# Performance work log

Hardware: AMD Instinct MI355X
Metric: run time of the kernel (lower is better)

Reference implementation:

```python
import math
import jax, jax.numpy as jnp
from jax import lax
import numpy as np

D_MODEL = 1024
BATCH = 32
SEQ = 256
DEPTH = 2
DEC_BATCH = 4
DEC_SEQ = 4096
PAST_LEN = 512

GRID_W = 64
N_MIXERS = 4
GROUP_WIDTH = D_MODEL // N_MIXERS
HEAD_DIM = 64
N_HEADS = GROUP_WIDTH // HEAD_DIM
WIN_KV_HEADS = 2
WIN_GROUPS = N_HEADS // WIN_KV_HEADS
WINDOW = 128
WIN_BLOCK = 128
Q_BLOCK = 128
DIFF_DIM = HEAD_DIM // 2
REC_CHUNK = 16
FFN_HIDDEN = ((8 * D_MODEL // 3 + 255) // 256) * 256
ROPE_BASE = 10000.0
EPS = 1e-6
MASK_VALUE = -1e30
SPLIT_SIZES = ((GROUP_WIDTH,) * 4
               + (GROUP_WIDTH, WIN_KV_HEADS * HEAD_DIM, WIN_KV_HEADS * HEAD_DIM)
               + (GROUP_WIDTH,) * 3
               + (GROUP_WIDTH,) * 5)
IN_WIDTH = sum(SPLIT_SIZES)
SPLIT_POINTS = tuple(int(s) for s in np.cumsum(SPLIT_SIZES)[:-1])


F32 = jnp.float32


def rmsnorm(x, g):
    xf = x.astype(F32)
    y = xf * lax.rsqrt(jnp.mean(xf * xf, axis=-1, keepdims=True) + EPS)
    return (y * g.astype(F32)).astype(x.dtype)


def rope_axis(x, pos):
    half = x.shape[-1] // 2
    inv = ROPE_BASE ** (-jnp.arange(half, dtype=F32) / half)
    ang = pos.astype(F32)[:, None] * inv[None, :]
    cos, sin = jnp.cos(ang), jnp.sin(ang)
    xf = x.astype(F32)
    x1, x2 = xf[..., :half], xf[..., half:]
    return jnp.concatenate([x1 * cos - x2 * sin, x2 * cos + x1 * sin], axis=-1).astype(x.dtype)


def rope_2d(x, row, col):
    d = x.shape[-1] // 2
    return jnp.concatenate([rope_axis(x[..., :d], row), rope_axis(x[..., d:], col)], axis=-1)


def grid_positions(n_tokens):
    n_rows = n_tokens // GRID_W
    row = jnp.repeat(jnp.arange(n_rows), GRID_W)
    col = jnp.tile(jnp.arange(GRID_W), n_rows)
    return row, col


def split_heads(x, n):
    b, l, _ = x.shape
    return x.reshape(b, l, n, -1).transpose(0, 2, 1, 3)


def merge_heads(x):
    b, n, l, d = x.shape
    return x.transpose(0, 2, 1, 3).reshape(b, l, n * d)


def chunk_recurrence(q, k, v, log_f, s0):
    b, h, l, dk = q.shape
    dv = v.shape[-1]
    n = l // REC_CHUNK
    shp = lambda a: a.astype(F32).reshape(b, h, n, REC_CHUNK, a.shape[-1])
    qc, kc, vc, lf = shp(q), shp(k), shp(v), shp(log_f)
    cum = jnp.cumsum(lf, axis=3)
    last = cum[:, :, :, -1:, :]
    causal = jnp.tril(jnp.ones((REC_CHUNK, REC_CHUNK), bool))[:, :, None]
    rel = cum[:, :, :, :, None, :] - cum[:, :, :, None, :, :]
    decay = jnp.where(causal, jnp.exp(jnp.where(causal, rel, 0.0)), 0.0)
    attn = jnp.einsum('bhntd,bhnsd,bhntsd->bhnts', qc, kc, decay)
    o_intra = jnp.einsum('bhnts,bhnsv->bhntv', attn, vc)
    u = jnp.einsum('bhnsd,bhnsv->bhndv', kc * jnp.exp(last - cum), vc)
    dec = jnp.exp(last[:, :, :, 0])

    def step(s, inp):
        d_n, u_n = inp
        return d_n[..., None] * s + u_n, s

    s_fin, s_in = lax.scan(step, s0.astype(F32), (jnp.moveaxis(dec, 2, 0), jnp.moveaxis(u, 2, 0)))
    s_in = jnp.moveaxis(s_in, 0, 2)
    o_inter = jnp.einsum('bhntd,bhndv->bhntv', qc * jnp.exp(cum), s_in)
    o = (o_intra + o_inter).reshape(b, h, l, dv).astype(v.dtype)
    return o, s_fin.astype(v.dtype)


def bidir_recurrence(q, k_f, k_b, v, lf_f, lf_b, s0_f, s0_b):
    flip = lambda a: jnp.flip(a, axis=2)
    o_f, s_f = chunk_recurrence(q, k_f, v, lf_f, s0_f)
    o_b, s_b = chunk_recurrence(flip(q), flip(k_b), flip(v), flip(lf_b), s0_b)
    return o_f + flip(o_b), jnp.stack([s_f, s_b], axis=1)


def block_attention(q, k, v, sink=None):
    b, hk, g, lq, d = q.shape
    nb = lq // Q_BLOCK
    qb = jnp.moveaxis(q.reshape(b, hk, g, nb, Q_BLOCK, d), 3, 0)
    kf = k.astype(F32)
    scale = d ** -0.5

    def attend(qi):
        s = jnp.einsum('bhgqd,bhkd->bhgqk', qi.astype(F32), kf) * scale
        if sink is not None:
            s_sink = jnp.broadcast_to(sink.astype(F32)[None, :, :, None, None], s.shape[:-1] + (1,))
            p = jax.nn.softmax(jnp.concatenate([s_sink, s], axis=-1), axis=-1)[..., 1:]
        else:
            p = jax.nn.softmax(s, axis=-1)
        return jnp.einsum('bhgqk,bhkv->bhgqv', p.astype(v.dtype), v)

    o = lax.map(attend, qb)
    return jnp.moveaxis(o, 0, 3).reshape(b, hk, g, lq, v.shape[-1])


def window_attention(q, k, v, k_ctx, v_ctx, sink):
    b, hk, g, l, d = q.shape
    nb = l // WIN_BLOCK
    pad = ((0, 0), (0, 0), (WIN_BLOCK, WIN_BLOCK), (0, 0))

    def bands(a):
        ap = jnp.pad(a, pad).reshape(b, hk, nb + 2, WIN_BLOCK, a.shape[-1])
        return jnp.concatenate([ap[:, :, :-2], ap[:, :, 1:-1], ap[:, :, 2:]], axis=3)

    kb, vb = bands(k), bands(v)
    qb = q.reshape(b, hk, g, nb, WIN_BLOCK, d).astype(F32)
    scale = d ** -0.5
    s_loc = jnp.einsum('bhgnqd,bhnkd->bhgnqk', qb, kb.astype(F32)) * scale
    q_pos = jnp.arange(l).reshape(nb, WIN_BLOCK)
    k_pos = (jnp.arange(nb)[:, None] - 1) * WIN_BLOCK + jnp.arange(3 * WIN_BLOCK)[None, :]
    valid = ((k_pos[:, None, :] >= 0) & (k_pos[:, None, :] < l)
             & (jnp.abs(q_pos[:, :, None] - k_pos[:, None, :]) <= WINDOW))
    s_loc = jnp.where(valid, s_loc, MASK_VALUE)
    s_ctx = jnp.einsum('bhgnqd,bhkd->bhgnqk', qb, k_ctx.astype(F32)) * scale
    s_sink = jnp.broadcast_to(sink.astype(F32)[None, :, :, None, None, None], s_loc.shape[:-1] + (1,))
    probs = jax.nn.softmax(jnp.concatenate([s_sink, s_loc, s_ctx], axis=-1), axis=-1)
    n_loc = 3 * WIN_BLOCK
    p_loc = jnp.where(valid, probs[..., 1:1 + n_loc], 0.0).astype(v.dtype)
    p_ctx = probs[..., 1 + n_loc:].astype(v.dtype)
    o = (jnp.einsum('bhgnqk,bhnkv->bhgnqv', p_loc, vb)
         + jnp.einsum('bhgnqk,bhkv->bhgnqv', p_ctx, v_ctx.astype(v.dtype)))
    return o.reshape(b, hk, g, l, -1)


def hgrn_gate(z, lb):
    lbh = lb.astype(F32).reshape(N_HEADS, 1, HEAD_DIM)
    zf = z.astype(F32)
    f = lbh + (1.0 - lbh) * jax.nn.sigmoid(zf)
    log_f = jnp.log(jnp.maximum(f, 1e-30))
    k = (1.0 - lbh) * jax.nn.sigmoid(-zf)
    return log_f, k


def token_mixing(h, p, lam_init, lb, ctx, pos):
    b, l, _ = h.shape
    latent = ctx is not None
    (rq, rk, rv, rg, wq, wk, wv, dq, dk, dv, hq, hzf, hzb, hi, hg) = jnp.split(
        h @ p['w_in'], SPLIT_POINTS, axis=-1)

    rq = split_heads(rq, N_HEADS)
    rk = split_heads(rk, N_HEADS) * (HEAD_DIM ** -0.5)
    rv = split_heads(rv, N_HEADS)
    if latent:
        rq, rk = rope_2d(rq, *pos), rope_2d(rk, *pos)
    log_gamma = -jnp.exp(p['ret_decay'].astype(F32))
    lg_f = jnp.broadcast_to(log_gamma[0][None, :, None, None], rq.shape)
    lg_b = jnp.broadcast_to(log_gamma[1][None, :, None, None], rq.shape)
    s0 = ctx['ret'] if latent else jnp.zeros((b, 2, N_HEADS, HEAD_DIM, HEAD_DIM), F32)
    o_ret, st_ret = bidir_recurrence(rq, rk, rk, rv, lg_f, lg_b, s0[:, 0], s0[:, 1])
    o_ret = merge_heads(rmsnorm(o_ret, p['ret_norm'].reshape(N_HEADS, 1, HEAD_DIM))) * jax.nn.silu(rg)

    wq = rmsnorm(split_heads(wq, N_HEADS), p['win_qn'])
    wk = rmsnorm(split_heads(wk, WIN_KV_HEADS), p['win_kn'])
    wv = split_heads(wv, WIN_KV_HEADS)
    sink = p['win_sink'].reshape(WIN_KV_HEADS, WIN_GROUPS)
    if latent:
        wq, wk = rope_2d(wq, *pos), rope_2d(wk, *pos)
        o_win = window_attention(wq.reshape(b, WIN_KV_HEADS, WIN_GROUPS, l, HEAD_DIM), wk, wv,
                                 ctx['win_k'], ctx['win_v'], sink)
    else:
        o_win = block_attention(wq.reshape(b, WIN_KV_HEADS, WIN_GROUPS, l, HEAD_DIM), wk, wv, sink)
    o_win = merge_heads(o_win.reshape(b, N_HEADS, l, HEAD_DIM))

    dq = rmsnorm(dq.reshape(b, l, N_HEADS, 2, DIFF_DIM).transpose(0, 2, 3, 1, 4), p['diff_qn'])
    dk = rmsnorm(dk.reshape(b, l, N_HEADS, 2, DIFF_DIM).transpose(0, 2, 3, 1, 4), p['diff_kn'])
    dv = split_heads(dv, N_HEADS)
    if latent:
        dq, dk = rope_2d(dq, *pos), rope_2d(dk, *pos)
        keys = jnp.concatenate([dk, ctx['diff_k'].astype(dk.dtype)], axis=3)
        vals = jnp.concatenate([dv, ctx['diff_v'].astype(dv.dtype)], axis=2)
    else:
        keys, vals = dk, dv
    o1 = block_attention(dq[:, :, 0:1], keys[:, :, 0], vals)
    o2 = block_attention(dq[:, :, 1:2], keys[:, :, 1], vals)
    lq1, lk1, lq2, lk2 = p['diff_lambda'].astype(F32)
    lam = jnp.exp(jnp.sum(lq1 * lk1)) - jnp.exp(jnp.sum(lq2 * lk2)) + lam_init
    o_diff = (o1[:, :, 0].astype(F32) - lam * o2[:, :, 0].astype(F32)).astype(h.dtype)
    o_diff = merge_heads(rmsnorm(o_diff, p['diff_norm'].reshape(N_HEADS, 1, HEAD_DIM))) * (1.0 - lam_init)

    hq = split_heads(hq, N_HEADS)
    hi = split_heads(hi, N_HEADS)
    lf_f, k_f = hgrn_gate(split_heads(hzf, N_HEADS), lb[0])
    lf_b, k_b = hgrn_gate(split_heads(hzb, N_HEADS), lb[1])
    s0 = ctx['hgrn'] if latent else jnp.zeros((b, 2, N_HEADS, HEAD_DIM, HEAD_DIM), F32)
    o_h, st_h = bidir_recurrence(hq, k_f, k_b, hi, lf_f, lf_b, s0[:, 0], s0[:, 1])
    o_h = merge_heads(rmsnorm(o_h, p['hgrn_norm'].reshape(N_HEADS, 1, HEAD_DIM))) * jax.nn.silu(hg)

    out = jnp.concatenate([o_ret, o_win, o_diff, o_h], axis=-1) @ p['w_out']
    new = None if latent else dict(ret=st_ret, win_k=wk, win_v=wv, diff_k=dk, diff_v=dv, hgrn=st_h)
    return out, new


def trunk_layer(x, cond, p, lam_init, lb, ctx, pos):
    mod = (jax.nn.silu(cond) @ p['w_ada'] + p['b_ada']).reshape(cond.shape[0], 6, 1, D_MODEL)
    sh1, sc1, g1, sh2, sc2, g2 = [mod[:, i] for i in range(6)]
    h = rmsnorm(x, p['norm1']) * (1.0 + sc1) + sh1
    mix, new = token_mixing(h, p, lam_init, lb, ctx, pos)
# ... rest of the reference not shown
```

## Files before the change

### kernel.hip

```cpp
#include <hip/hip_runtime.h>
#include <hip/hip_cooperative_groups.h>
#include <cstdio>
namespace cg = cooperative_groups;

typedef unsigned short u16;
typedef __attribute__((ext_vector_type(8))) short bf16x8;
typedef __attribute__((ext_vector_type(4))) short s16x4;
typedef __attribute__((ext_vector_type(4))) float f32x4;
#define DI __device__ __forceinline__
#define MFMA(a, b, c) __builtin_amdgcn_mfma_f32_16x16x32_bf16((a), (b), (c), 0, 0, 0)

constexpr int NPT = 8192;
constexpr int GT = 12288;
constexpr int NGROUP = 2;
constexpr int PW = 2176;
constexpr int NCH = GT / 64;
constexpr float EPS = 1e-6f;
constexpr float LOG2E = 1.4426950408889634f;

constexpr int PC_RQ = 0, PC_RK = 256, PC_RG = 512, PC_WQ = 768, PC_WK = 1024, PC_DQ = 1152, PC_DK = 1408, PC_HQ = 1664, PC_HG = 1920;
constexpr int VH_RET = 0, VH_WIN = 4, VH_DIFF = 6, VH_HGRN = 10;

constexpr size_t OFF_MOD = 16384;
constexpr size_t OFF_ROPEA = OFF_MOD + 2 * 5 * 6144 * 4;
// ... 600 lines not shown
  const u16* VT = (const u16*)(P.ws + OFF_VT);
  const float* LF = (const float*)(P.ws + OFF_LF);
  u16* sV = (u16*)smem; float* sCf = (float*)(smem + 9216); float* sCb = (float*)(smem + 26624); u16* sKf = (u16*)(smem + 44032); u16* sKb = (u16*)(smem + 53248);
  const int ltok0 = chunk * 64;
  const int vh = (stream == 0 ? VH_RET : VH_HGRN) + h;
  __syncthreads();
#pragma unroll
  for (int i = 0; i < 2; ++i) { const int c = tid + 256 * i; const int dv = c >> 3, ch = c & 7; *(uint4*)((char*)sV + dv * 144 + ch * 16) = *(const uint4*)(VT + (size_t)(vh * 64 + dv) * GT + ltok0 + ch * 8); }
  if (stream == 0) {
    const float lgf = -__expf(P.ret_decay[(l * 2 + 0) * 4 + h]), lgb = -__expf(P.ret_decay[(l * 2 + 1) * 4 + h]);
#pragma unroll
    for (int i = 0; i < 16; ++i) { const int e = tid + 256 * i; const int s = e >> 6, d = e & 63; sCf[s * 68 + d] = (float)(s + 1) * lgf; sCb[s * 68 + d] = (float)(s + 1) * lgb; }
    __syncthreads();
  } else {
#pragma unroll
    for (int i = 0; i < 4; ++i) {
      const int c = tid + 256 * i; const int s = c >> 4, d4 = (c & 15) * 4;
      *(float4*)(sCf + s * 68 + d4) = *(const float4*)(LF + ((size_t)0 * GT + ltok0 + s) * 256 + h * 64 + d4);
      *(float4*)(sCb + s * 68 + d4) = *(const float4*)(LF + ((size_t)1 * GT + ltok0 + s) * 256 + h * 64 + d4);
    }
    __syncthreads();
    const int d = tid & 63, part = tid >> 6;
    float af = 0.f, ab = 0.f;
#pragma unroll
    for (int i = 0; i < 16; ++i) { const int s = part * 16 + i; af += sCf[s * 68 + d]; sCf[s * 68 + d] = af; ab += sCb[s * 68 + d]; sCb[s * 68 + d] = ab; }
    __syncthreads();
    float of = 0.f, ob = 0.f;
    for (int p = 0; p < part; ++p) { of += sCf[(p * 16 + 15) * 68 + d]; ob += sCb[(p * 16 + 15) * 68 + d]; }
    __syncthreads();
#pragma unroll
    for (int i = 0; i < 16; ++i) { const int s = part * 16 + i; sCf[s * 68 + d] += of; sCb[s * 68 + d] += ob; }
    __syncthreads();
  }
  {
    const int s = tid & 63, db = (tid >> 6) * 16;
    const u16* kp = Pb + (size_t)(ltok0 + s) * PW + PC_RK + h * 64 + db;
#pragma unroll
    for (int i = 0; i < 16; ++i) {
      const int d = db + i;
      const float cf = sCf[s * 68 + d], cfp = s > 0 ? sCf[(s - 1) * 68 + d] : 0.f, lastf = sCf[63 * 68 + d];
      const float cbv = sCb[s * 68 + d], cbp = s > 0 ? sCb[(s - 1) * 68 + d] : 0.f;
      float kf, kb;
      if (stream == 0) { kf = bf2f(kp[i]); kb = kf; } else { kf = 1.f - __expf(cf - cfp); kb = 1.f - __expf(cbv - cbp); }
      sKf[d * 72 + s] = f2bf(kf * __expf(lastf - cf));
      sKb[d * 72 + s] = f2bf(kb * __expf(cbp));
    }
  }
  __syncthreads();
  float* ST = (float*)(P.ws + OFF_ST); float* DEC = (float*)(P.ws + OFF_DEC);
#pragma unroll
  for (int dir = 0; dir < 2; ++dir) {
    const u16* sK = dir ? sKb : sKf;
    float* dst = ST + ((size_t)((stream * NCH + chunk) * 2 + dir) * 4 + h) * 4096;
#pragma unroll
    for (int nt = 0; nt < 4; ++nt) {
      f32x4 acc = (f32x4){0.f, 0.f, 0.f, 0.f};
#pragma unroll
      for (int ks = 0; ks < 2; ++ks) {
        bf16x8 a = *(const bf16x8*)((const char*)sV + (16 * w + fr) * 144 + (ks * 4 + fq) * 16);
        bf16x8 bb = *(const bf16x8*)((const char*)sK + (nt * 16 + fr) * 144 + (ks * 4 + fq) * 16);
        acc = MFMA(a, bb, acc);
      }
#pragma unroll
      for (int r = 0; r < 4; ++r) dst[(16 * w + fq * 4 + r) * 64 + nt * 16 + fr] = acc[r];
    }
  }
  if (tid < 128) {
    const int dir = tid >> 6, d = tid & 63;
    DEC[((size_t)((stream * NCH + chunk) * 2 + dir) * 4 + h) * 64 + d] = __expf((dir ? sCb : sCf)[63 * 68 + d]);
  }
}

DI void scan_phase(const Params& P, int l, int g) {
  const int tid = get_tid();
  const int nseq = (g == 0) ? 33 : 3;
  float* ST = (float*)(P.ws + OFF_ST); const float* DEC = (const float*)(P.ws + OFF_DEC);
  for (int it = blockIdx.x; it < nseq * 256; it += gridDim.x) {
    const int sl = it >> 8, r = it & 255;
    const int stream = r >> 7, dir = (r >> 6) & 1, h = (r >> 4) & 3, slice = r & 15;
    const int e = slice * 256 + tid; const int dv = e >> 6, dk = e & 63;
    int chunk0, nch, b; bool samp;
    if (g == 0) { if (sl < 32) { samp = false; b = sl; chunk0 = sl * 4; nch = 4; } else { samp = true; b = 0; chunk0 = 128; nch = 64; } }
    else { samp = true; b = 1 + sl; chunk0 = sl * 64; nch = 64; }
    float s = 0.f;
    if (samp) { const float* s0 = (stream == 0 ? P.state_ret : P.state_hgrn); s = s0[((size_t)((b * 2 + l) * 2 + dir) * 4 + h) * 4096 + dk * 64 + dv]; }
    for (int c0 = 0; c0 < nch; c0 += 4) {
      float u[4], d[4]; size_t idx[4];
#pragma unroll
      for (int q = 0; q < 4; ++q) {
        const int ci = c0 + q; const int c = dir == 0 ? chunk0 + ci : chunk0 + nch - 1 - ci;
        const size_t base = (size_t)((stream * NCH + c) * 2 + dir) * 4 + h;
        idx[q] = base * 4096 + e; u[q] = ST[idx[q]]; d[q] = DEC[base * 64 + dk];
      }
#pragma unroll
      for (int q = 0; q < 4; ++q) { ST[idx[q]] = s; s = d[q] * s + u[q]; }
    }
    if (!samp) { float* so = P.out + (stream == 0 ? O_SRET : O_SHG); so[((size_t)((b * 2 + l) * 2 + dir) * 4 + h) * 4096 + dk * 64 + dv] = s; }
  }
}

DI void gla_out_item(const Params& P, int l, int g, int stream, int chunk, int h, char* smem) {
  const int tid = get_tid(), lane = tid & 63, w = tid >> 6, fr = lane & 15, fq = lane >> 4;
  const u16* Pb = (const u16*)(P.ws + OFF_PB);
  const u16* VT = (const u16*)(P.ws + OFF_VT);
  const float* LF = (const float*)(P.ws + OFF_LF);
  const float* ST = (const float*)(P.ws + OFF_ST);
  u16* MIX = (u16*)(P.ws + OFF_HB);
  char* sQ = smem; char* sK = smem + 8192; float* sC = (float*)(smem + 16384); char* sV = smem + 33792; char* sS = smem + 43008;
  const int ltok0 = chunk * 64;
  const int qcol = (stream == 0 ? PC_RQ : PC_HQ) + h * 64, gcol = (stream == 0 ? PC_RG : PC_HG) + h * 64;
  const int vh = (stream == 0 ? VH_RET : VH_HGRN) + h;
  f32x4 of[4];
#pragma unroll
  for (int i = 0; i < 4; ++i) of[i] = (f32x4){0.f, 0.f, 0.f, 0.f};
#pragma unroll 1
  for (int pass = 0; pass < 2; ++pass) {
    __syncthreads();
#pragma unroll
    for (int i = 0; i < 2; ++i) {
      const int c = tid + 256 * i; const int row = c >> 3, ch = c & 7;
      const int tok = pass ? ltok0 + 63 - row : ltok0 + row;
      *(uint4*)(sQ + row * 128 + ((ch ^ (row & 7)) * 16)) = *(const uint4*)(Pb + (size_t)tok * PW + qcol + ch * 8);
      if (stream == 0) *(uint4*)(sK + row * 128 + ((ch ^ (row & 7)) * 16)) = *(const uint4*)(Pb + (size_t)tok * PW + PC_RK + h * 64 + ch * 8);
      uint4 vv = *(const uint4*)(VT + (size_t)(vh * 64 + row) * GT + ltok0 + ch * 8);
      if (pass) {
        uint4 t;
        t.x = (vv.w >> 16) | (vv.w << 16); t.y = (vv.z >> 16) | (vv.z << 16); t.z = (vv.y >> 16) | (vv.y << 16); t.w = (vv.x >> 16) | (vv.x << 16);
        *(uint4*)(sV + row * 144 + (7 - ch) * 16) = t;
      } else *(uint4*)(sV + row * 144 + ch * 16) = vv;
    }
    {
      const int dv = tid >> 2, part = tid & 3;
      const float* sp = ST + ((size_t)((stream * NCH + chunk) * 2 + pass) * 4 + h) * 4096 + dv * 64 + part * 16;
      float t[16];
#pragma unroll
      for (int i = 0; i < 4; ++i) { float4 f = *(const float4*)(sp + 4 * i); t[4 * i] = f.x; t[4 * i + 1] = f.y; t[4 * i + 2] = f.z; t[4 * i + 3] = f.w; }
#pragma unroll
      for (int hh = 0; hh < 2; ++hh) {
        uint4 o4; o4.x = pack2(t[8 * hh], t[8 * hh + 1]); o4.y = pack2(t[8 * hh + 2], t[8 * hh + 3]); o4.z = pack2(t[8 * hh + 4], t[8 * hh + 5]); o4.w = pack2(t[8 * hh + 6], t[8 * hh + 7]);
        const int ch = part * 2 + hh;
        *(uint4*)(sS + dv * 128 + ((ch ^ (dv & 7)) * 16)) = o4;
      }
    }
    if (stream == 0) {
      const float lg = -__expf(P.ret_decay[(l * 2 + pass) * 4 + h]);
#pragma unroll
      for (int i = 0; i < 16; ++i) { const int e = tid + 256 * i; const int s = e >> 6, d = e & 63; sC[s * 68 + d] = (float)(s + 1) * lg; }
      __syncthreads();
    } else {
#pragma unroll
      for (int i = 0; i < 4; ++i) {
        const int c = tid + 256 * i; const int row = c >> 4, d4 = (c & 15) * 4;
        const int tok = pass ? ltok0 + 63 - row : ltok0 + row;
        *(float4*)(sC + row * 68 + d4) = *(const float4*)(LF + ((size_t)pass * GT + tok) * 256 + h * 64 + d4);
      }
      __syncthreads();
      {
        const int row = tid >> 2, part = tid & 3;
        float t[16];
#pragma unroll
        for (int i = 0; i < 16; ++i) t[i] = 1.f - __expf(sC[row * 68 + part * 16 + i]);
#pragma unroll
        for (int hh = 0; hh < 2; ++hh) {
          uint4 o4; o4.x = pack2(t[8 * hh], t[8 * hh + 1]); o4.y = pack2(t[8 * hh + 2], t[8 * hh + 3]); o4.z = pack2(t[8 * hh + 4], t[8 * hh + 5]); o4.w = pack2(t[8 * hh + 6], t[8 * hh + 7]);
          const int ch = part * 2 + hh;
          *(uint4*)(sK + row * 128 + ((ch ^ (row & 7)) * 16)) = o4;
        }
      }
      __syncthreads();
      const int d = tid & 63, part = tid >> 6;
      float a = 0.f;
#pragma unroll
      for (int i = 0; i < 16; ++i) { const int s = part * 16 + i; a += sC[s * 68 + d]; sC[s * 68 + d] = a; }
      __syncthreads();
      float off = 0.f;
      for (int p = 0; p < part; ++p) off += sC[(p * 16 + 15) * 68 + d];
      __syncthreads();
#pragma unroll
      for (int i = 0; i < 16; ++i) { const int s = part * 16 + i; sC[s * 68 + d] += off; }
      __syncthreads();
    }
    const int j = pass ? 3 - w : w;
    const int rowq = 16 * j + fr;
    bf16x8 qB[2], qI[2];
    float cj[2][8];
#pragma unroll
    for (int ks = 0; ks < 2; ++ks) {
      const int d0 = ks * 32 + fq * 8;
      bf16x8 q8 = *(const bf16x8*)(sQ + rowq * 128 + (((ks * 4 + fq) ^ (rowq & 7)) * 16));
      float4 c0 = *(const float4*)(sC + rowq * 68 + d0), c1 = *(const float4*)(sC + rowq * 68 + d0 + 4);
      float cq[8] = {c0.x, c0.y, c0.z, c0.w, c1.x, c1.y, c1.z, c1.w};
      if (j > 0) {
        float4 j0 = *(const float4*)(sC + (16 * j - 1) * 68 + d0), j1 = *(const float4*)(sC + (16 * j - 1) * 68 + d0 + 4);
        cj[ks][0] = j0.x; cj[ks][1] = j0.y; cj[ks][2] = j0.z; cj[ks][3] = j0.w; cj[ks][4] = j1.x; cj[ks][5] = j1.y; cj[ks][6] = j1.z; cj[ks][7] = j1.w;
      } else {
#pragma unroll
        for (int e = 0; e < 8; ++e) cj[ks][e] = 0.f;
      }
      union { bf16x8 v; unsigned u[4]; } ub, ui;
#pragma unroll
      for (int e = 0; e < 4; ++e) {
        float q0 = bf2f((u16)q8[2 * e]), q1 = bf2f((u16)q8[2 * e + 1]);
        ub.u[e] = pack2(q0 * __expf(cq[2 * e] - cj[ks][2 * e]), q1 * __expf(cq[2 * e + 1] - cj[ks][2 * e + 1]));
        ui.u[e] = pack2(q0 * __expf(cq[2 * e]), q1 * __expf(cq[2 * e + 1]));
      }
      qB[ks] = ub.v; qI[ks] = ui.v;
    }
    f32x4 st[4];
#pragma unroll
    for (int i = 0; i < 4; ++i) {
      st[i] = (f32x4){0.f, 0.f, 0.f, 0.f};
      if (i <= j) {
        const int rowk = 16 * i + fr;
#pragma unroll
        for (int ks = 0; ks < 2; ++ks) {
          const int d0 = ks * 32 + fq * 8;
          bf16x8 k8 = *(const bf16x8*)(sK + rowk * 128 + (((ks * 4 + fq) ^ (rowk & 7)) * 16));
          float4 c0 = *(const float4*)(sC + rowk * 68 + d0), c1 = *(const float4*)(sC + rowk * 68 + d0 + 4);
          float ck[8] = {c0.x, c0.y, c0.z, c0.w, c1.x, c1.y, c1.z, c1.w};
          union { bf16x8 v; unsigned u[4]; } ua;
#pragma unroll
          for (int e = 0; e < 4; ++e) {
            float k0 = bf2f((u16)k8[2 * e]), k1 = bf2f((u16)k8[2 * e + 1]);
            ua.u[e] = pack2(k0 * __expf(fminf(cj[ks][2 * e] - ck[2 * e], 80.f)), k1 * __expf(fminf(cj[ks][2 * e + 1] - ck[2 * e + 1], 80.f)));
          }
          st[i] = MFMA(ua.v, qB[ks], st[i]);
        }
        if (i == j) {
#pragma unroll
          for (int r = 0; r < 4; ++r) if (fq * 4 + r > fr) st[i][r] = 0.f;
        }
      }
    }
    f32x4 o[4];
#pragma unroll
    for (int i = 0; i < 4; ++i) o[i] = (f32x4){0.f, 0.f, 0.f, 0.f};
#pragma unroll
    for (int kk = 0; kk < 2; ++kk) {
      if (2 * kk <= j) {
        union { bf16x8 v; unsigned u[4]; } pk;
        pk.u[0] = pack2(st[2 * kk][0], st[2 * kk][1]); pk.u[1] = pack2(st[2 * kk][2], st[2 * kk][3]);
        pk.u[2] = pack2(st[2 * kk + 1][0], st[2 * kk + 1][1]); pk.u[3] = pack2(st[2 * kk + 1][2], st[2 * kk + 1][3]);
#pragma unroll
        for (int mt = 0; mt < 4; ++mt) {
          s16x4 lo = *(const s16x4*)(sV + (mt * 16 + fr) * 144 + (kk * 32 + fq * 4) * 2);
          s16x4 hi = *(const s16x4*)(sV + (mt * 16 + fr) * 144 + (kk * 32 + 16 + fq * 4) * 2);
          bf16x8 a = __builtin_shufflevector(lo, hi, 0, 1, 2, 3, 4, 5, 6, 7);
          o[mt] = MFMA(a, pk.v, o[mt]);
        }
      }
    }
#pragma unroll
    for (int ks = 0; ks < 2; ++ks)
#pragma unroll
      for (int mt = 0; mt < 4; ++mt) {
        const int rs = mt * 16 + fr;
        bf16x8 a = *(const bf16x8*)(sS + rs * 128 + (((ks * 4 + fq) ^ (rs & 7)) * 16));
        o[mt] = MFMA(a, qI[ks], o[mt]);
      }
    if (pass == 0) {
#pragma unroll
      for (int mt = 0; mt < 4; ++mt) of[mt] = o[mt];
    } else {
      const int srcl = (lane & 48) | (15 - fr);
#pragma unroll
      for (int mt = 0; mt < 4; ++mt)
#pragma unroll
        for (int r = 0; r < 4; ++r) of[mt][r] += __shfl(o[mt][r], srcl);
    }
  }
  const int tok = ltok0 + 16 * w + fr;
  float ss = 0.f;
#pragma unroll
  for (int mt = 0; mt < 4; ++mt)
#pragma unroll
    for (int r = 0; r < 4; ++r) ss += of[mt][r] * of[mt][r];
  ss += __shfl_xor(ss, 16); ss += __shfl_xor(ss, 32);
  const float rs = rsqrtf(ss * (1.f / 64.f) + EPS);
  const float* gnp = (stream == 0 ? P.ret_norm_g : P.hgrn_norm_g) + l * 256 + h * 64;
  u16* dst = MIX + (size_t)tok * 1024 + (stream == 0 ? 0 : 768) + h * 64;
#pragma unroll
  for (int mt = 0; mt < 4; ++mt) {
    const int dv = mt * 16 + fq * 4;
    float4 gn = *(const float4*)(gnp + dv);
    uint2 gt = *(const uint2*)(Pb + (size_t)tok * PW + gcol + dv);
    float g0 = bf2f((u16)(gt.x & 0xffff)), g1 = bf2f((u16)(gt.x >> 16)), g2 = bf2f((u16)(gt.y & 0xffff)), g3 = bf2f((u16)(gt.y >> 16));
    uint2 v; v.x = pack2(of[mt][0] * rs * gn.x * g0, of[mt][1] * rs * gn.y * g1); v.y = pack2(of[mt][2] * rs * gn.z * g2, of[mt][3] * rs * gn.w * g3);
    *(uint2*)(dst + dv) = v;
  }
}

DI void mix1_phase(const Params& P, int l, int g, char* smem) {
  constexpr int N_DIFF = 768, N_WIN = 384, N_ST = 2 * NCH * 4;
  for (int it = blockIdx.x; it < N_DIFF + N_WIN + N_ST; it += gridDim.x) {
    if (it < N_DIFF) attn_item<1>(P, l, g, it, smem);
    else if (it < N_DIFF + N_WIN) attn_item<0>(P, l, g, it - N_DIFF, smem);
    else { int r = it - N_DIFF - N_WIN; int stream = r / (NCH * 4); int rr = r % (NCH * 4); gla_state_item(P, l, g, stream, rr >> 2, rr & 3, smem); }
  }
}
DI void mix3_phase(const Params& P, int l, int g, char* smem) {
  for (int it = blockIdx.x; it < 2 * NCH * 4; it += gridDim.x) { int stream = it / (NCH * 4); int rr = it % (NCH * 4); gla_out_item(P, l, g, stream, rr >> 2, rr & 3, smem); }
}

__global__ void __launch_bounds__(256, 2) hybrid_megakernel(Params P) {
  __shared__ __attribute__((aligned(16))) char smem[65536];
  cg::grid_group grid = cg::this_grid();
  prep_phase(P, smem);
  grid.sync();
  for (int l = 0; l < 2; ++l) {
    for (int g = 0; g < NGROUP; ++g) {
      norm_phase(P, l, g, 0);
      grid.sync();
      gemm_phase<EPI_IN>(P, l, g, smem);
      grid.sync();
      mix1_phase(P, l, g, smem);
      grid.sync();
      scan_phase(P, l, g);
      grid.sync();
      mix3_phase(P, l, g, smem);
      grid.sync();
      gemm_phase<EPI_OUT>(P, l, g, smem);
      grid.sync();
      norm_phase(P, l, g, 1);
      grid.sync();
      gemm_phase<EPI_FFN_IN>(P, l, g, smem);
      grid.sync();
      gemm_phase<EPI_FFN_OUT>(P, l, g, smem);
    }
  }
}

extern "C" void kernel_launch(void* const* d_in, const int* in_sizes, int n_in, void* d_out, int out_size, void* d_ws, size_t ws_size,
                              hipStream_t stream) {
  static int grid_blocks = 0;
  if (!grid_blocks) {
    int dev = 0, cus = 0, per_cu = 0;
    hipGetDevice(&dev);
    hipDeviceGetAttribute(&cus, hipDeviceAttributeMultiprocessorCount, dev);
    hipOccupancyMaxActiveBlocksPerMultiprocessor(&per_cu, hybrid_megakernel, 256, 0);
    if (per_cu > 2) per_cu = 2;
    if (per_cu < 1) per_cu = 1;
    grid_blocks = cus * per_cu;
  }
  if (ws_size < WS_TOTAL) fprintf(stderr, "workspace too small: %zu < %zu\n", ws_size, (size_t)WS_TOTAL);
  Params p{};
  const float** pp = (const float**)&p;
  for (int i = 0; i < 29; ++i) pp[i] = (const float*)d_in[i];
  p.out = (float*)d_out;
  p.ws = (char*)d_ws;
  void* args[] = {&p};
  hipError_t e = hipLaunchCooperativeKernel((void*)hybrid_megakernel, dim3(grid_blocks), dim3(256), args, 0, stream);
  if (e != hipSuccess) fprintf(stderr, "cooperative launch failed: %s (grid %d)\n", hipGetErrorString(e), grid_blocks);
}
```

Baseline: 7.946 ms.

## Replace cooperative grid.sync with hierarchical per-XCD atomic barrier

Swaps the cooperative-groups grid barrier between phases for a two-level barrier. Blocks first arrive on a counter for their own XCD, and one leader per XCD then arrives on a global counter. This is meant to cut contention and cross-die atomic traffic at each of the many phase boundaries in the megakernel. It adds spin-wait timeout logic, a memset of the first 16 KB of the workspace before each launch, and a risk of incorrect memory visibility across XCDs if the fences are insufficient.

Measured after the change: 6.377 ms. 19.7% less time.

```diff
diff --git a/kernel.hip b/kernel.hip
--- a/kernel.hip
+++ b/kernel.hip
@@ -926,29 +926,95 @@
   for (int it = blockIdx.x; it < 2 * NCH * 4; it += gridDim.x) { int stream = it / (NCH * 4); int rr = it % (NCH * 4); gla_out_item(P, l, g, stream, rr >> 2, rr & 3, smem); }
 }
 
+#define XB_TMO      128
+#define XB_XCNT(j)  (256  + 64 * (j))
+#define XB_XSUB(j)  (1280 + 64 * (j))
+#define XB_XGEN(j)  (2304 + 64 * (j))
+#define XB_TOP      3328
+#define XB_TOPGEN   3392
+#define XCD_BAR_WORDS 3456
+#define XB_SPIN_CAP (1u << 22)
+#define LAS __attribute__((address_space(3)))
+DI unsigned xb_ld(unsigned* p) { return __hip_atomic_load(p, __ATOMIC_RELAXED, __HIP_MEMORY_SCOPE_AGENT); }
+DI unsigned xb_add(unsigned* p, unsigned v) { return __hip_atomic_fetch_add(p, v, __ATOMIC_RELAXED, __HIP_MEMORY_SCOPE_AGENT); }
+DI unsigned xb_xcc_id() { return (unsigned)__builtin_amdgcn_s_getreg((3 << 11) | 20) & 0xFu; }
+#define XB_SPIN(cond, bar) do { unsigned _sp = 0; while (cond) { __builtin_amdgcn_s_sleep(1); \
+    if ((++_sp & 255u) == 0u) { if (xb_ld(&(bar)[XB_TMO])) break; if (_sp > XB_SPIN_CAP) { atomicAdd(&(bar)[XB_TMO], 1u); break; } } } } while (0)
+struct XcdBarrier { unsigned* bar; unsigned x; volatile LAS unsigned* st; };
+DI XcdBarrier xcd_barrier_post(unsigned* bar, volatile LAS unsigned* st) {
+  XcdBarrier b; b.bar = bar; b.x = xb_xcc_id(); b.st = st;
+  if (threadIdx.x == 0) (void)xb_add(&bar[XB_XCNT(b.x)], 1u);
+  return b;
+}
+DI void xcd_barrier_complete(unsigned* bar, unsigned x, unsigned& nloc, unsigned& nx) {
+  const unsigned G = gridDim.x * gridDim.y * gridDim.z;
+  unsigned sum, cnt, mine, sp = 0u;
+  for (;;) {
+    sum = 0u; cnt = 0u; mine = 0u;
+#pragma unroll
+    for (unsigned j = 0; j < 16; ++j) { const unsigned c = xb_ld(&bar[XB_XCNT(j)]); sum += c; cnt += (c > 0u) ? 1u : 0u; mine = (j == x) ? c : mine; }
+    if (sum == G) break;
+    __builtin_amdgcn_s_sleep(1);
+    if ((++sp & 255u) == 0u) { if (xb_ld(&bar[XB_TMO])) break; if (sp > XB_SPIN_CAP) { atomicAdd(&bar[XB_TMO], 1u); break; } }
+  }
+  nloc = mine > 0u ? mine : 1u; nx = cnt > 0u ? cnt : 1u;
+}
+DI void xcd_barrier(const XcdBarrier& b) {
+  asm volatile("s_waitcnt vmcnt(0)" ::: "memory");
+  __syncthreads();
+  if (threadIdx.x == 0) {
+    unsigned* bar = b.bar;
+    __builtin_amdgcn_s_waitcnt(0);
+    unsigned nloc = b.st[0], nx = b.st[1];
+    if (nloc == 0u) { xcd_barrier_complete(bar, b.x, nloc, nx); b.st[0] = nloc; b.st[1] = nx; }
+    const unsigned old = xb_add(&bar[XB_XSUB(b.x)], 1u);
+    const unsigned gen = old / nloc;
+    if (old + 1u == (gen + 1u) * nloc) {
+      __builtin_amdgcn_fence(__ATOMIC_RELEASE, "agent");
+      asm volatile("s_waitcnt vmcnt(0)" ::: "memory");
+      const unsigned og = xb_add(&bar[XB_TOP], 1u);
+      const unsigned tg = og / nx;
+      if (og + 1u == (tg + 1u) * nx) xb_add(&bar[XB_TOPGEN], 1u);
+      else XB_SPIN(xb_ld(&bar[XB_TOPGEN]) == tg, bar);
+      __builtin_amdgcn_fence(__ATOMIC_ACQUIRE, "agent");
+      xb_add(&bar[XB_XGEN(b.x)], 1u);
+      asm volatile("s_waitcnt vmcnt(0)" ::: "memory");
+    } else {
+      XB_SPIN(xb_ld(&bar[XB_XGEN(b.x)]) == gen, bar);
+      __builtin_amdgcn_fence(__ATOMIC_ACQUIRE, "agent");
+      asm volatile("s_waitcnt vmcnt(0)" ::: "memory");
+    }
+  }
+  __syncthreads();
+}
+
 __global__ void __launch_bounds__(256, 2) hybrid_megakernel(Params P) {
   __shared__ __attribute__((aligned(16))) char smem[65536];
+  __shared__ uint4 xb_words;
   cg::grid_group grid = cg::this_grid();
+  if (threadIdx.x == 0) xb_words = make_uint4(0u, 0u, 0u, 0u);
+  __syncthreads();
+  XcdBarrier xb = xcd_barrier_post((unsigned*)P.ws, (volatile LAS unsigned*)&xb_words);
   prep_phase(P, smem);
   grid.sync();
   for (int l = 0; l < 2; ++l) {
     for (int g = 0; g < NGROUP; ++g) {
       norm_phase(P, l, g, 0);
-      grid.sync();
+      xcd_barrier(xb);
       gemm_phase<EPI_IN>(P, l, g, smem);
-      grid.sync();
+      xcd_barrier(xb);
       mix1_phase(P, l, g, smem);
-      grid.sync();
+      xcd_barrier(xb);
       scan_phase(P, l, g);
-      grid.sync();
+      xcd_barrier(xb);
       mix3_phase(P, l, g, smem);
-      grid.sync();
+      xcd_barrier(xb);
       gemm_phase<EPI_OUT>(P, l, g, smem);
-      grid.sync();
+      xcd_barrier(xb);
       norm_phase(P, l, g, 1);
-      grid.sync();
+      xcd_barrier(xb);
       gemm_phase<EPI_FFN_IN>(P, l, g, smem);
-      grid.sync();
+      xcd_barrier(xb);
       gemm_phase<EPI_FFN_OUT>(P, l, g, smem);
     }
   }
@@ -972,6 +1038,7 @@
   for (int i = 0; i < 29; ++i) pp[i] = (const float*)d_in[i];
   p.out = (float*)d_out;
   p.ws = (char*)d_ws;
+  hipMemsetAsync(d_ws, 0, 16384, stream);
   void* args[] = {&p};
   hipError_t e = hipLaunchCooperativeKernel((void*)hybrid_megakernel, dim3(grid_blocks), dim3(256), args, 0, stream);
   if (e != hipSuccess) fprintf(stderr, "cooperative launch failed: %s (grid %d)\n", hipGetErrorString(e), grid_blocks);
```
